# Kernel optimization log

Measured on AMD Instinct MI355X. Metric: run time of the kernel, lower is better.

## Reference

```python
"""Hybrid decoder layer with parallel head groups (Hymba-style integration).

Inputs:
  x            (BATCH, SEQ, D_MODEL) float32 residual stream
  meta_tokens  (N_META, D_MODEL) learned meta tokens, prepended to every sequence
  per-layer parameters stacked on a leading DEPTH axis
Output:
  (BATCH, SEQ, D_MODEL) residual stream after DEPTH layers, meta tokens dropped.

Each layer: sandwich RMSNorm around ONE mixer sub-layer. The normalised input
goes through one combined input projection whose columns are partitioned into
  [RG-LRU input | RG-LRU SiLU gate | Conformer GLU pre-activation (2x) | Conformer SiLU gate].
Head group A (Griffin RG-LRU, 16 heads): causal depthwise conv (width 4) ->
block-diagonal recurrence / input gates -> real-gated linear recurrence.
Head group B (Conformer conv module, 16 channel groups): GLU -> causal depthwise
conv (width 31) -> LayerNorm over channels -> swish -> pointwise projection.
Each branch output is multiplied by SiLU(gate); branches are concatenated and
mapped back by one output projection; post-RMSNorm output is added to x.
"""
import jax, jax.numpy as jnp
from jax import lax

D_MODEL = 2048
BATCH = 4
SEQ = 2048
DEPTH = 1

N_META = 16
D_MIX = D_MODEL
D_LRU = D_MIX // 2
D_CONF = D_MIX - D_LRU
LRU_HEADS = 16
LRU_HEAD_DIM = D_LRU // LRU_HEADS
LRU_CONV_WIDTH = 4
CONF_KERNEL = 31
LRU_C = 8.0
EPS = 1e-6
IN_COLS = 2 * D_LRU + 3 * D_CONF


def rms_norm(x, w):
    xf = x.astype(jnp.float32)
    var = jnp.mean(xf * xf, axis=-1, keepdims=True)
    return (xf * lax.rsqrt(var + EPS) * w.astype(jnp.float32)).astype(x.dtype)


def layer_norm(x, w, b):
    xf = x.astype(jnp.float32)
    mu = jnp.mean(xf, axis=-1, keepdims=True)
    var = jnp.mean(jnp.square(xf - mu), axis=-1, keepdims=True)
    y = (xf - mu) * lax.rsqrt(var + EPS) * w.astype(jnp.float32) + b.astype(jnp.float32)
    return y.astype(x.dtype)


def causal_depthwise_conv(x, w, b):
    k, c = w.shape
    y = lax.conv_general_dilated(
        x, w.reshape(k, 1, c).astype(x.dtype),
        window_strides=(1,), padding=[(k - 1, 0)],
        dimension_numbers=("NWC", "WIO", "NWC"),
        feature_group_count=c)
    return y + b.astype(x.dtype)


def rg_lru(x, w_a, b_a, w_x, b_x, lam):
    bsz, t, _ = x.shape
    xh = x.reshape(bsz, t, LRU_HEADS, LRU_HEAD_DIM)
    r = jax.nn.sigmoid(jnp.einsum("bthi,hij->bthj", xh, w_a).reshape(bsz, t, D_LRU) + b_a)
    i = jax.nn.sigmoid(jnp.einsum("bthi,hij->bthj", xh, w_x).reshape(bsz, t, D_LRU) + b_x)
    log_a = -LRU_C * r.astype(jnp.float32) * jax.nn.softplus(-lam.astype(jnp.float32))
    a = jnp.exp(log_a)
    mult = jnp.sqrt(-jnp.expm1(2.0 * log_a))
    u = mult * (i * x).astype(jnp.float32)

    def combine(left, right):
        a1, b1 = left
        a2, b2 = right
        return a1 * a2, a2 * b1 + b2

    _, h = lax.associative_scan(combine, (a, u), axis=1)
    return h.astype(x.dtype)


def conformer_conv(u, dw_w, dw_b, ln_w, ln_b, pw_w, pw_b):
    v = u[..., :D_CONF] * jax.nn.sigmoid(u[..., D_CONF:])
    v = causal_depthwise_conv(v, dw_w, dw_b)
    v = jax.nn.silu(layer_norm(v, ln_w, ln_b))
    return v @ pw_w + pw_b


def setup_inputs(seed: int = 0) -> dict:
    key = jax.random.key(seed)
    ks = jax.random.split(key, 24)
    f32 = jnp.float32
    n = lambda k, shape, s: jax.random.normal(k, shape, f32) * s
    x = n(ks[0], (BATCH, SEQ, D_MODEL), 1.0)
    meta_tokens = n(ks[1], (N_META, D_MODEL), 1.0)
    pre_norm_w = 1.0 + n(ks[2], (DEPTH, D_MODEL), 0.02)
    post_norm_w = 1.0 + n(ks[3], (DEPTH, D_MODEL), 0.02)
    w_in = n(ks[4], (DEPTH, D_MODEL, IN_COLS), D_MODEL ** -0.5)
    b_in = n(ks[5], (DEPTH, IN_COLS), 0.01)
    lru_conv_w = n(ks[6], (DEPTH, LRU_CONV_WIDTH, D_LRU), LRU_CONV_WIDTH ** -0.5)
    lru_conv_b = n(ks[7], (DEPTH, D_LRU), 0.01)
    w_gate_a = n(ks[8], (DEPTH, LRU_HEADS, LRU_HEAD_DIM, LRU_HEAD_DIM), LRU_HEAD_DIM ** -0.5)
    b_gate_a = n(ks[9], (DEPTH, D_LRU), 0.01)
    w_gate_x = n(ks[10], (DEPTH, LRU_HEADS, LRU_HEAD_DIM, LRU_HEAD_DIM), LRU_HEAD_DIM ** -0.5)
    b_gate_x = n(ks[11], (DEPTH, D_LRU), 0.01)
    a_c = jax.random.uniform(ks[12], (DEPTH, D_LRU), f32, 0.9, 0.999)
    a0 = a_c ** (1.0 / LRU_C)
    lru_lambda = jnp.log(a0) - jnp.log1p(-a0)
    conf_dw_w = n(ks[13], (DEPTH, CONF_KERNEL, D_CONF), CONF_KERNEL ** -0.5)
    conf_dw_b = n(ks[14], (DEPTH, D_CONF), 0.01)
    conf_ln_w = 1.0 + n(ks[15], (DEPTH, D_CONF), 0.02)
    conf_ln_b = n(ks[16], (DEPTH, D_CONF), 0.01)
    conf_pw_w = n(ks[17], (DEPTH, D_CONF, D_CONF), D_CONF ** -0.5)
    conf_pw_b = n(ks[18], (DEPTH, D_CONF), 0.01)
    w_out = n(ks[19], (DEPTH, D_MIX, D_MODEL), D_MIX ** -0.5)
    return {
        "x": x, "meta_tokens": meta_tokens,
        "pre_norm_w": pre_norm_w, "post_norm_w": post_norm_w,
        "w_in": w_in, "b_in": b_in,
        "lru_conv_w": lru_conv_w, "lru_conv_b": lru_conv_b,
        "w_gate_a": w_gate_a, "b_gate_a": b_gate_a,
        "w_gate_x": w_gate_x, "b_gate_x": b_gate_x,
        "lru_lambda": lru_lambda,
        "conf_dw_w": conf_dw_w, "conf_dw_b": conf_dw_b,
        "conf_ln_w": conf_ln_w, "conf_ln_b": conf_ln_b,
        "conf_pw_w": conf_pw_w, "conf_pw_b": conf_pw_b,
        "w_out": w_out,
    }


def reference(x, meta_tokens, pre_norm_w, post_norm_w, w_in, b_in,
              lru_conv_w, lru_conv_b, w_gate_a, b_gate_a, w_gate_x, b_gate_x,
              lru_lambda, conf_dw_w, conf_dw_b, conf_ln_w, conf_ln_b,
              conf_pw_w, conf_pw_b, w_out):
    bsz = x.shape[0]
    meta = jnp.broadcast_to(meta_tokens.astype(x.dtype)[None], (bsz, N_META, D_MODEL))
    h = jnp.concatenate([meta, x], axis=1)
    for l in range(DEPTH):
        hn = rms_norm(h, pre_norm_w[l])
        z = hn @ w_in[l] + b_in[l]
        x_lru = z[..., :D_LRU]
        g_lru = z[..., D_LRU:2 * D_LRU]
        u_conf = z[..., 2 * D_LRU:2 * D_LRU + 2 * D_CONF]
        g_conf = z[..., 2 * D_LRU + 2 * D_CONF:]
        xc = causal_depthwise_conv(x_lru, lru_conv_w[l], lru_conv_b[l])
        y_lru = rg_lru(xc, w_gate_a[l], b_gate_a[l], w_gate_x[l], b_gate_x[l],
                       lru_lambda[l]) * jax.nn.silu(g_lru)
        y_conf = conformer_conv(u_conf, conf_dw_w[l], conf_dw_b[l], conf_ln_w[l],
                                conf_ln_b[l], conf_pw_w[l], conf_pw_b[l]) * jax.nn.silu(g_conf)
        y = jnp.concatenate([y_lru, y_conf], axis=-1) @ w_out[l]
        h = h + rms_norm(y, post_norm_w[l])
    return h[:, N_META:]
```

## Files before the change

### kernel.hip

```cpp
#include <hip/hip_runtime.h>
#include <cstdio>
#include <cstdint>
#include <utility>

#define LAS __attribute__((address_space(3)))
typedef unsigned short bf16_t;
typedef short bf16x8 __attribute__((ext_vector_type(8)));
typedef float f32x4 __attribute__((ext_vector_type(4)));
typedef float f32x2 __attribute__((ext_vector_type(2)));
typedef unsigned u32x4 __attribute__((ext_vector_type(4)));
typedef unsigned u32x2 __attribute__((ext_vector_type(2)));

constexpr int DM = 2048, NBATCH = 4, SEQ = 2048, NMETA = 16, MX = NBATCH * SEQ  , MPAD = MX + 256  , NIN = 5120, DL = 1024, DC = 1024;
constexpr int ZC_XL = 0, ZC_GL = 1024, ZC_U1 = 2048, ZC_U2 = 3072, ZC_GC = 4096;
constexpr float EPS = 1e-6f;
constexpr size_t MiB = 1u << 20;
constexpr size_t WS_W1T = 1 * MiB;
constexpr size_t WS_W3T = 22 * MiB;
constexpr size_t WS_WPT = 30 * MiB;
constexpr size_t WS_HN = 32 * MiB;
constexpr size_t WS_Z = 66 * MiB;
constexpr size_t WS_VLN = 150 * MiB;
constexpr size_t WS_Y = 166 * MiB;
constexpr size_t WS_PART = 198 * MiB;
constexpr size_t WS_CARRY = 199 * MiB;
constexpr size_t WS_END = 200 * MiB;
static_assert(WS_W1T + (size_t)NIN * DM * 2 <= WS_W3T && WS_HN + (size_t)MPAD * DM * 2 <= WS_Z && WS_Z + (size_t)MPAD * NIN * 2 <= WS_VLN, "ws map");
constexpr int LDS_BYTES = 149504, L_MISC = 148480;
constexpr size_t WS_CTL = 0, CTL_BYTES = 32768;
constexpr unsigned INIT_TOKEN = 0x5EEDC0DEu;
constexpr int PROBE_SYNC = 0, PROBE_P0 = 0, PROBE_P1 = 0, PROBE_P2B = 0, PROBE_P3 = 0;

__device__ __forceinline__ unsigned cvt_pk_bf16(float lo, float hi) { unsigned r; asm volatile("v_cvt_pk_bf16_f32 %0, %1, %2" : "=v"(r) : "v"(lo), "v"(hi)); return r; }
__device__ __forceinline__ float bf_lo(unsigned w) { return __uint_as_float(w << 16); }
__device__ __forceinline__ float bf_hi(unsigned w) { return __uint_as_float(w & 0xffff0000u); }
__device__ __forceinline__ float sigm(float x) { return __builtin_amdgcn_rcpf(1.0f + __expf(-x)); }
__device__ __forceinline__ float siluf(float x) { return x * sigm(x); }


#define XB_TMO      128
#define XB_XCNT(j)  (256  + 64 * (j))
#define XB_XSUB(j)  (1280 + 64 * (j))
#define XB_XGEN(j)  (2304 + 64 * (j))
#define XB_TOP      3328
#define XB_TOPGEN   3392
#define XCD_BAR_WORDS 3456
#define XB_SPIN_CAP (1u << 18)
__device__ __forceinline__ unsigned xb_ld(unsigned* p)              { return __hip_atomic_load(p, __ATOMIC_RELAXED, __HIP_MEMORY_SCOPE_AGENT); }
__device__ __forceinline__ unsigned xb_add(unsigned* p, unsigned v) { return __hip_atomic_fetch_add(p, v, __ATOMIC_RELAXED, __HIP_MEMORY_SCOPE_AGENT); }
__device__ __forceinline__ unsigned xb_xcc_id() { return (unsigned)__builtin_amdgcn_s_getreg((3 << 11) | 20) & 0xFu; }
#define XB_SPIN(cond, bar) do { unsigned _sp = 0; while (cond) { __builtin_amdgcn_s_sleep(1); \
    if ((++_sp & 255u) == 0u) { if (xb_ld(&(bar)[XB_TMO])) break; if (_sp > XB_SPIN_CAP) { atomicAdd(&(bar)[XB_TMO], 1u); break; } } } } while (0)
struct XcdBarrier { unsigned* bar; unsigned x; volatile LAS unsigned* st; };
__device__ __forceinline__ XcdBarrier xcd_barrier_post(unsigned* bar, volatile LAS unsigned* st) {
    XcdBarrier b; b.bar = bar; b.x = xb_xcc_id(); b.st = st;
    if (threadIdx.x == 0) (void)xb_add(&bar[XB_XCNT(b.x)], 1u);
    return b;
}
__device__ __forceinline__ void xcd_barrier_complete(unsigned* bar, unsigned x, unsigned& nloc, unsigned& nx) {
    const unsigned G = gridDim.x * gridDim.y * gridDim.z;
    unsigned sum, cnt, mine, sp = 0u;
    for (;;) {
        sum = 0u; cnt = 0u; mine = 0u;
#pragma unroll
        for (unsigned j = 0; j < 16; ++j) { const unsigned c = xb_ld(&bar[XB_XCNT(j)]); sum += c; cnt += (c > 0u) ? 1u : 0u; mine = (j == x) ? c : mine; }
        if (sum == G) break;
        __builtin_amdgcn_s_sleep(1);
        if ((++sp & 255u) == 0u) { if (xb_ld(&bar[XB_TMO])) break; if (sp > XB_SPIN_CAP) { atomicAdd(&bar[XB_TMO], 1u); break; } }
    }
    nloc = mine > 0u ? mine : 1u; nx = cnt > 0u ? cnt : 1u;
}
__device__ __forceinline__ void xcd_barrier(const XcdBarrier& b) {
    asm volatile("s_waitcnt vmcnt(0)" ::: "memory");
    __syncthreads();
    if (threadIdx.x == 0) {
        unsigned* bar = b.bar;
        __builtin_amdgcn_s_waitcnt(0);
        unsigned nloc = b.st[0], nx = b.st[1];
        if (nloc == 0u) { xcd_barrier_complete(bar, b.x, nloc, nx); b.st[0] = nloc; b.st[1] = nx; }
        const unsigned old = xb_add(&bar[XB_XSUB(b.x)], 1u);
        const unsigned gen = old / nloc;
        if (old + 1u == (gen + 1u) * nloc) {
            __builtin_amdgcn_fence(__ATOMIC_RELEASE, "agent");
            asm volatile("s_waitcnt vmcnt(0)" ::: "memory");
            const unsigned og = xb_add(&bar[XB_TOP], 1u);
            const unsigned tg = og / nx;
            if (og + 1u == (tg + 1u) * nx) xb_add(&bar[XB_TOPGEN], 1u);
            else XB_SPIN(xb_ld(&bar[XB_TOPGEN]) == tg, bar);
            __builtin_amdgcn_fence(__ATOMIC_ACQUIRE, "agent");
            xb_add(&bar[XB_XGEN(b.x)], 1u);
            asm volatile("s_waitcnt vmcnt(0)" ::: "memory");
        } else {
            XB_SPIN(xb_ld(&bar[XB_XGEN(b.x)]) == gen, bar);
            __builtin_amdgcn_fence(__ATOMIC_ACQUIRE, "agent");
            asm volatile("s_waitcnt vmcnt(0)" ::: "memory");
        }
    }
    __syncthreads();
}

namespace pg8 {
#define PG8_LAS __attribute__((address_space(3)))
constexpr int BM = 256, BK = 64, HALF = 128, HTB = HALF * BK * 2, STAGE_BYTES = 8 * HTB, NXCD = 8, WGM = 8;
__host__ __device__ __forceinline__ int lds_byte(int r, int c) { const int st = (r >> 4) * 2 + (c >> 5), rr = r & 15, cc = c & 31, ob = rr * 64 + cc * 2; return st * 1024 + (ob ^ (((ob >> 9) & 1) << 5)); }
__host__ __device__ __forceinline__ void stage_rc(int b, int& R, int& C) { const int st = b / 1024, sb = b % 1024, swz = sb ^ (((sb >> 9) & 1) << 5); R = (st >> 1) * 16 + swz / 64; C = (st & 1) * 32 + (swz % 64) / 2; }
__host__ __device__ __forceinline__ int perm32(int rho) { const int n = rho >> 4, i = rho & 15; return 8 * (i >> 2) + 4 * n + (i & 3); }
struct Unit { int pm, pn; };
struct Gemm { const bf16_t* A; const bf16_t* Bt; int M, N, K; };
struct StaticOrder {
    int nM, nN, nwg, G, c, nlim;
    __host__ __device__ void init(int M, int N, int G_, int c_) { nM = M / BM; nN = N / BM; nwg = nM * nN; G = G_; c = c_; nlim = nwg; }
    __host__ __device__ bool at(long L, Unit& u) const {
        int wgid = (int)L; { const int q = nwg / NXCD, r = nwg % NXCD, xcd = wgid % NXCD, off = wgid / NXCD; wgid = (xcd < r ? xcd * (q + 1) : r * (q + 1) + (xcd - r) * q) + off; }
        const int nig = WGM * nN, gid = wgid / nig, fm = gid * WGM, gsz = (nM - fm) < WGM ? (nM - fm) : WGM;
        u.pm = fm + ((wgid % nig) % gsz); u.pn = (wgid % nig) / gsz; return true;
    }
    __host__ __device__ bool next(int i, Unit& u) const { const long L = (long)i * G + c; if (L >= nlim) return false; return at(L, u); }
    __device__ __forceinline__ void a_ready(const Unit&) const {}
    __device__ __forceinline__ void done(const Unit&) const {}
};
struct EpiZ {
    static constexpr bool PERM = true, AFTER_DRAIN = false;
    bf16_t* O; int ldc; const float* bias; int pn_off;
    template <int NAI> __device__ __forceinline__ void run(const f32x4 (&acc)[NAI][2][4][2], int rowbase, int pn_, int wr, int wc, int fr, int fq) const {
        const int row0 = rowbase + wr * 64 + fr; const int pn = pn_ + pn_off;
        const bool glu = (pn >= 8 && pn < 16);
        const int cin = wc * 32 + 8 * fq;
        const int bc0 = glu ? ZC_U1 + 128 * (pn - 8) + cin : pn * BM + cin;
        const int bc1 = glu ? ZC_U2 + 128 * (pn - 8) + cin : pn * BM + HALF + cin;
        f32x4 bv[2][2];
#pragma unroll
        for (int n = 0; n < 2; ++n) { bv[0][n] = *(const f32x4*)(bias + bc0 + 4 * n); bv[1][n] = *(const f32x4*)(bias + bc1 + 4 * n); }
        if (glu) {
#pragma unroll
            for (int ai = 0; ai < NAI; ++ai)
#pragma unroll
                for (int m = 0; m < 4; ++m) { bf16_t* rowp = O + (size_t)(row0 + ai * HALF + m * 16) * ldc + bc0;
                    const f32x4 a0 = acc[ai][0][m][0] + bv[0][0], a1 = acc[ai][0][m][1] + bv[0][1], g0 = acc[ai][1][m][0] + bv[1][0], g1 = acc[ai][1][m][1] + bv[1][1];
                    u32x4 w; w.x = cvt_pk_bf16(a0[0] * sigm(g0[0]), a0[1] * sigm(g0[1])); w.y = cvt_pk_bf16(a0[2] * sigm(g0[2]), a0[3] * sigm(g0[3]));
                    w.z = cvt_pk_bf16(a1[0] * sigm(g1[0]), a1[1] * sigm(g1[1])); w.w = cvt_pk_bf16(a1[2] * sigm(g1[2]), a1[3] * sigm(g1[3]));
                    *(u32x4*)rowp = w; }
        } else {
#pragma unroll
            for (int ai = 0; ai < NAI; ++ai)
#pragma unroll
                for (int m = 0; m < 4; ++m) { bf16_t* rowp = O + (size_t)(row0 + ai * HALF + m * 16) * ldc + bc0;
#pragma unroll
                    for (int bj = 0; bj < 2; ++bj) { const f32x4 v0 = acc[ai][bj][m][0] + bv[bj][0], v1 = acc[ai][bj][m][1] + bv[bj][1];
                        u32x4 w; w.x = cvt_pk_bf16(v0[0], v0[1]); w.y = cvt_pk_bf16(v0[2], v0[3]); w.z = cvt_pk_bf16(v1[0], v1[1]); w.w = cvt_pk_bf16(v1[2], v1[3]);
                        *(u32x4*)(rowp + bj * HALF) = w; } }
        }
    }
};
struct EpiPW {
    static constexpr bool PERM = true, AFTER_DRAIN = false;
    bf16_t* Y; const bf16_t* Z; const float* bias;
    template <int NAI> __device__ __forceinline__ void run(const f32x4 (&acc)[NAI][2][4][2], int rowbase, int pn, int wr, int wc, int fr, int fq) const {
        const int row0 = rowbase + wr * 64 + fr; const int col0 = pn * BM + wc * 32 + 8 * fq;
        f32x4 bv[2][2];
#pragma unroll
        for (int bj = 0; bj < 2; ++bj)
#pragma unroll
            for (int n = 0; n < 2; ++n) bv[bj][n] = *(const f32x4*)(bias + col0 + bj * HALF + 4 * n);
#pragma unroll
        for (int ai = 0; ai < NAI; ++ai)
#pragma unroll
            for (int m = 0; m < 4; ++m) { const size_t row = (size_t)(row0 + ai * HALF + m * 16);
#pragma unroll
                for (int bj = 0; bj < 2; ++bj) { const f32x4 v0 = acc[ai][bj][m][0] + bv[bj][0], v1 = acc[ai][bj][m][1] + bv[bj][1];
                    const u32x4 g = *(const u32x4*)(Z + row * NIN + ZC_GC + col0 + bj * HALF);
                    u32x4 w;
                    w.x = cvt_pk_bf16(v0[0] * siluf(bf_lo(g.x)), v0[1] * siluf(bf_hi(g.x)));
                    w.y = cvt_pk_bf16(v0[2] * siluf(bf_lo(g.y)), v0[3] * siluf(bf_hi(g.y)));
                    w.z = cvt_pk_bf16(v1[0] * siluf(bf_lo(g.z)), v1[1] * siluf(bf_hi(g.z)));
                    w.w = cvt_pk_bf16(v1[2] * siluf(bf_lo(g.w)), v1[3] * siluf(bf_hi(g.w)));
                    *(u32x4*)(Y + row * DM + DL + col0 + bj * HALF) = w; } }
    }
};
struct EpiOut {
    static constexpr bool PERM = false, AFTER_DRAIN = true;
    const float* x; float* out; const float* pw; float* part; unsigned* cnt;
    __device__ __forceinline__ void fused(f32x4 (&acc)[2][2][4][2], const Unit& u, int wr, int wc, int fr, int fq, PG8_LAS unsigned char* lds, int wid, int lane) const {
        PG8_LAS float* P = (PG8_LAS float*)lds;
        PG8_LAS float* S = (PG8_LAS float*)(lds + 8192);
#pragma unroll
        for (int ai = 0; ai < 2; ++ai)
#pragma unroll
            for (int m = 0; m < 4; ++m) { float s = 0.f;
#pragma unroll
                for (int bj = 0; bj < 2; ++bj)
#pragma unroll
                    for (int n = 0; n < 2; ++n) { const f32x4 v = acc[ai][bj][m][n]; s += (v[0] * v[0] + v[1] * v[1]) + (v[2] * v[2] + v[3] * v[3]); }
                s += __shfl_xor(s, 16); s += __shfl_xor(s, 32);
                if (fq == 0) P[(ai * HALF + wr * 64 + m * 16 + fr) * 4 + wc] = s; }
        __syncthreads();
        const int tid = wid * 64 + lane;
        if (tid < 256) { const float t = (P[tid * 4 + 0] + P[tid * 4 + 1]) + (P[tid * 4 + 2] + P[tid * 4 + 3]); __hip_atomic_store(part + (size_t)(u.pm * BM + tid) * 8 + u.pn, t, __ATOMIC_RELAXED, __HIP_MEMORY_SCOPE_AGENT);
            asm volatile("s_waitcnt vmcnt(0)" ::: "memory");
            if (lane == 0) __hip_atomic_fetch_add(cnt + 64 * u.pm, 1u, __ATOMIC_RELAXED, __HIP_MEMORY_SCOPE_AGENT); }
        PG8_LAS float* T = (PG8_LAS float*)(lds + 9216);
        constexpr int TS = 260;
        const size_t gbase = (size_t)(u.pm * BM) * DM + (size_t)u.pn * BM + 4 * lane;
        f32x4 xr[16];
        f32x4 xr2[16];
        if (wid != 0) {
#pragma unroll
            for (int rr = 0; rr < 16; ++rr) xr[rr] = __builtin_nontemporal_load((const f32x4*)(x + gbase + (size_t)(wid * 16 + rr) * DM));
        }
#pragma unroll
        for (int m = 0; m < 4; ++m)
#pragma unroll
            for (int bj = 0; bj < 2; ++bj)
#pragma unroll
                for (int n = 0; n < 2; ++n) *(PG8_LAS f32x4*)(T + (wr * 64 + m * 16 + fr) * TS + bj * HALF + wc * 32 + n * 16 + 4 * fq) = acc[0][bj][m][n];
        if (wid != 0) {
#pragma unroll
            for (int rr = 0; rr < 16; ++rr) xr2[rr] = __builtin_nontemporal_load((const f32x4*)(x + gbase + (size_t)(HALF + wid * 16 + rr) * DM));
        }
        if (wid == 0) {
            unsigned sp = 0;
            while ((unsigned)__builtin_amdgcn_readfirstlane(__hip_atomic_load(cnt + 64 * u.pm, __ATOMIC_RELAXED, __HIP_MEMORY_SCOPE_AGENT)) < 32u) { __builtin_amdgcn_s_sleep(2); if (++sp > (1u << 22)) break; }
            __builtin_amdgcn_fence(__ATOMIC_ACQUIRE, "agent");
            asm volatile("s_waitcnt vmcnt(0)" ::: "memory");
#pragma unroll
            for (int rr = 0; rr < 16; ++rr) { xr[rr] = __builtin_nontemporal_load((const f32x4*)(x + gbase + (size_t)(rr) * DM)); xr2[rr] = __builtin_nontemporal_load((const f32x4*)(x + gbase + (size_t)(HALF + rr) * DM)); }
        }
        __syncthreads();
        if (tid < 256) { const float* pp = part + (size_t)(u.pm * BM + tid) * 8; float t = 0.f;
#pragma unroll
            for (int k = 0; k < 8; ++k) t += __hip_atomic_load(pp + k, __ATOMIC_RELAXED, __HIP_MEMORY_SCOPE_AGENT);
            S[tid] = 1.0f / sqrtf(t * (1.0f / (float)DM) + EPS); }
        const f32x4 wv = *(const f32x4*)(pw + u.pn * BM + 4 * lane);
#pragma unroll
        for (int ai = 0; ai < 2; ++ai) {
            if (ai == 1) {
                __syncthreads();
#pragma unroll
                for (int m = 0; m < 4; ++m)
#pragma unroll
                    for (int bj = 0; bj < 2; ++bj)
#pragma unroll
                        for (int n = 0; n < 2; ++n) *(PG8_LAS f32x4*)(T + (wr * 64 + m * 16 + fr) * TS + bj * HALF + wc * 32 + n * 16 + 4 * fq) = acc[1][bj][m][n];
            }
            __syncthreads();
#pragma unroll
            for (int rr = 0; rr < 16; ++rr) { const int rl = wid * 16 + rr; const float rs = S[ai * HALF + rl];
                const f32x4 y = *(const PG8_LAS f32x4*)(T + rl * TS + 4 * lane);
                const f32x4 o = (ai == 0 ? xr[rr] : xr2[rr]) + y * rs * wv;
                __builtin_nontemporal_store(o, (f32x4*)(out + gbase + (size_t)(ai * HALF + rl) * DM)); }
        }
    }
};

template <class Epi, class Sched, bool ALIGN_EPI = false>
__device__ __forceinline__ void gemm_phase(PG8_LAS unsigned char* lds, const Gemm g, const Sched& S, const Epi& E) {
    int tid = threadIdx.x; asm volatile("" : "+v"(tid));
    const int wid = __builtin_amdgcn_readfirstlane(tid >> 6), lane = tid & 63, wr = wid >> 2, wc = wid & 3, fr = lane & 15, fq = lane >> 4;
    const int K = g.K, nt = K / BK;
    unsigned voffA[2], voffB[2];
#pragma unroll
    for (int i = 0; i < 2; ++i) { int R, C; stage_rc(tid * 16 + i * 8192, R, C); const int Rb = Epi::PERM ? ((R & ~31) + perm32(R & 31)) : R;
        voffA[i] = (unsigned)(R * K + C) * 2u; voffB[i] = (unsigned)(Rb * K + C) * 2u; }
    const size_t kstep = (size_t)(BK * 2);
    const size_t hstep = (size_t)HALF * K * 2;
    const size_t tstep = 2 * hstep;
    const unsigned ldsw = (unsigned)wid * 1024u;
    const int aoff = lds_byte(wr * 64 + fr, fq * 8), boff = lds_byte(wc * 32 + fr, fq * 8);
#define PG8_SA(b, h) (((b) * 2 + (h)) * HTB)
#define PG8_SB(b, h) ((4 + (b) * 2 + (h)) * HTB)
#define PG8_STAGE(bufoff, gbase, voff) do { _Pragma("unroll") for (int _i = 0; _i < 2; ++_i) \
        __builtin_amdgcn_global_load_lds((const unsigned*)((const char*)(gbase) + (voff)[_i]), (PG8_LAS unsigned*)(lds + (bufoff) + ldsw + _i * 8192), 16, 0, 0); } while (0)
#define PG8_LDA(dst, b, h) do { _Pragma("unroll") for (int m = 0; m < 4; ++m) _Pragma("unroll") for (int k = 0; k < 2; ++k) dst[m][k] = *(const PG8_LAS bf16x8*)(lds + PG8_SA(b, h) + aoff + m * 2048 + k * 1024); } while (0)
#define PG8_LDB(dst, b, h) do { _Pragma("unroll") for (int n = 0; n < 2; ++n) _Pragma("unroll") for (int k = 0; k < 2; ++k) dst[n][k] = *(const PG8_LAS bf16x8*)(lds + PG8_SB(b, h) + boff + n * 2048 + k * 1024); } while (0)
#define PG8_MMA(ai, bj, At, Bt) do { __builtin_amdgcn_s_setprio(1); _Pragma("unroll") for (int m = 0; m < 4; ++m) _Pragma("unroll") for (int n = 0; n < 2; ++n) _Pragma("unroll") for (int k = 0; k < 2; ++k) \
        acc[ai][bj][m][n] = __builtin_amdgcn_mfma_f32_16x16x32_bf16(Bt[n][k], At[m][k], acc[ai][bj][m][n], 0, 0, 0); __builtin_amdgcn_s_setprio(0); } while (0)
#define PG8_WAIT_V(n) asm volatile("s_waitcnt vmcnt(" #n ")" ::: "memory")
#define PG8_WAIT_L(n) asm volatile("s_waitcnt lgkmcnt(" #n ")" ::: "memory")
#define PG8_BAR __builtin_amdgcn_s_barrier()
#define PG8_SCHED __builtin_amdgcn_sched_barrier(0)
    Unit cur, nxt; int ui = 0;
    if (!S.next(0, cur)) return;
    f32x4 acc[2][2][4][2];
#pragma unroll
    for (int a = 0; a < 2; ++a)
#pragma unroll
        for (int b = 0; b < 2; ++b)
#pragma unroll
            for (int m = 0; m < 4; ++m)
#pragma unroll
                for (int n = 0; n < 2; ++n) acc[a][b][m][n] = (f32x4){0.f, 0.f, 0.f, 0.f};
    bf16x8 At[4][2], B0[2][2], B1[2][2];
    const char* cA = (const char*)g.A + (size_t)cur.pm * tstep; const char* cB = (const char*)g.Bt + (size_t)cur.pn * tstep;
    S.a_ready(cur);
    PG8_STAGE(PG8_SB(0, 0), cB, voffB); PG8_STAGE(PG8_SB(0, 1), cB + hstep, voffB); PG8_STAGE(PG8_SA(0, 0), cA, voffA); PG8_STAGE(PG8_SA(0, 1), cA + hstep, voffA);
    if (wr == 1) PG8_BAR;
    PG8_WAIT_V(2); PG8_BAR;
    PG8_STAGE(PG8_SB(1, 0), cB + kstep, voffB); PG8_STAGE(PG8_SA(1, 0), cA + kstep, voffA); PG8_STAGE(PG8_SB(1, 1), cB + hstep + kstep, voffB);
    PG8_WAIT_V(6); PG8_BAR;
    for (;;) {
        const bool has_next = S.next(ui + 1, nxt);
        const char* nA = has_next ? (const char*)g.A + (size_t)nxt.pm * tstep : cA; const char* nB = has_next ? (const char*)g.Bt + (size_t)nxt.pn * tstep : cB;
        for (int t = 0; t < nt; t += 2) {
            const bool last = (t == nt - 2);
            const char* a1 = cA + (size_t)(t + 1) * kstep;
            const char* a2 = last ? nA : cA + (size_t)(t + 2) * kstep; const char* b2 = last ? nB : cB + (size_t)(t + 2) * kstep;
            const char* a3 = a2 + kstep; const char* b3 = b2 + kstep;
            if (last && has_next) S.a_ready(nxt);
            PG8_LDB(B0, 0, 0); PG8_LDB(B1, 0, 1); PG8_SCHED; PG8_LDA(At, 0, 0); PG8_STAGE(PG8_SA(1, 1), a1 + hstep, voffA);
            PG8_WAIT_V(8); PG8_WAIT_L(0); PG8_BAR; PG8_MMA(0, 0, At, B0); PG8_MMA(0, 1, At, B1); PG8_BAR; PG8_SCHED;
            PG8_LDA(At, 0, 1); PG8_STAGE(PG8_SB(0, 0), b2, voffB); PG8_STAGE(PG8_SB(0, 1), b2 + hstep, voffB); PG8_STAGE(PG8_SA(0, 0), a2, voffA);
            PG8_WAIT_V(8); PG8_WAIT_L(0); PG8_BAR; PG8_MMA(1, 0, At, B0); PG8_MMA(1, 1, At, B1); PG8_BAR; PG8_SCHED;
            PG8_LDB(B0, 1, 0); PG8_LDB(B1, 1, 1); PG8_SCHED; PG8_LDA(At, 1, 0); PG8_STAGE(PG8_SA(0, 1), a2 + hstep, voffA);
            PG8_WAIT_V(8); PG8_WAIT_L(0); PG8_BAR; PG8_MMA(0, 0, At, B0); PG8_MMA(0, 1, At, B1); PG8_BAR; PG8_SCHED;
            PG8_LDA(At, 1, 1); PG8_STAGE(PG8_SB(1, 0), b3, voffB); PG8_STAGE(PG8_SB(1, 1), b3 + hstep, voffB); PG8_STAGE(PG8_SA(1, 0), a3, voffA);
            PG8_WAIT_V(8); PG8_WAIT_L(0); PG8_BAR; PG8_MMA(1, 0, At, B0); PG8_MMA(1, 1, At, B1); PG8_BAR; PG8_SCHED;
        }
        if constexpr (ALIGN_EPI) { if (wr == 0) PG8_BAR; }
        if constexpr (!Epi::AFTER_DRAIN) { E.template run<2>(acc, cur.pm * BM, cur.pn, wr, wc, fr, fq); S.done(cur); }
        if (!has_next) break;
#pragma unroll
        for (int a = 0; a < 2; ++a)
#pragma unroll
            for (int b = 0; b < 2; ++b)
#pragma unroll
                for (int m = 0; m < 4; ++m)
// ... 219 lines not shown
            const float a = __builtin_amdgcn_exp2f(c4[2] * rr);
            const float x2 = c4[3] * rr;
            float om_p = -x2 * __builtin_fmaf(x2, 0.5f, 1.0f), om_b = __builtin_fmaf(-a, a, 1.0f); asm volatile("" : "+v"(om_p), "+v"(om_b));
            const float om = x2 > -2e-3f ? om_p : om_b;
            const float mult = __builtin_amdgcn_sqrtf(om); const float u = mult * ii * xcv;
            if (j == 0) { p[0] = a; hh[0] = u; } else { p[j] = p[j - 1] * a; hh[j] = hh[j - 1] * a + u; } }
        float EP = cP[ct], EH = cH[ct];
#pragma unroll
        for (int q = 0; q < 3; ++q) { float tp = __shfl(p[3], r + 16 * q), th = __shfl(hh[3], r + 16 * q); tp = q < kq ? tp : 1.0f; th = q < kq ? th : 0.0f; EH = EH * tp + th; EP = EP * tp; }
        if (STASH) {
#pragma unroll
            for (int j = 0; j < 4; ++j) { sH[ct][j] = EH * p[j] + hh[j]; sP[ct][j] = EP * p[j]; } }
        const float tP = EP * p[3], tH = EH * p[3] + hh[3];
        cP[ct] = __shfl(tP, r + 48); cH[ct] = __shfl(tH, r + 48);
        if (ct & 1) __builtin_amdgcn_sched_barrier(0);
    }
    __builtin_amdgcn_wave_barrier();
}

__device__ __forceinline__ void lru_fill_tables(const Args& A, int uh, LAS unsigned char* lds, int tid) {
    for (int f = tid; f < 1024; f += 512) { const int l = f & 63, ks = (f >> 6) & 1, ct = (f >> 7) & 3, gsel = f >> 9; const int n = l & 15, kq = l >> 4;
        const float* wsrc = (gsel ? A.wgx : A.wga) + (size_t)uh * 4096 + (size_t)(32 * ks + 8 * kq) * 64 + 16 * ct + n;
        u32x4 p; p.x = cvt_pk_bf16(wsrc[0], wsrc[64]); p.y = cvt_pk_bf16(wsrc[128], wsrc[192]); p.z = cvt_pk_bf16(wsrc[256], wsrc[320]); p.w = cvt_pk_bf16(wsrc[384], wsrc[448]);
        *(LAS u32x4*)(lds + L_WL + ((gsel * 4 + ct) * 2 + ks) * 1024 + l * 16) = p; }
    if (tid < 320) { const int k = tid >> 6, c = tid & 63; ((LAS float*)(lds + L_CW))[tid] = k < 4 ? A.lcw[k * DL + 64 * uh + c] : A.lcb[64 * uh + c]; }
    if (tid < 64) { const int c = 64 * uh + tid; const float lm = A.lam[c]; const float sp = (-lm > 20.f) ? -lm : log1pf(__expf(-lm));
        *(LAS f32x4*)(lds + L_CST + tid * 16) = (f32x4){-1.44269504f * A.bga[c], -1.44269504f * A.bgx[c], -8.0f * sp * 1.44269504f, -16.0f * sp}; }
}

__global__ void __launch_bounds__(512, 2) mega(Args A) {
    extern __shared__ __attribute__((aligned(16))) unsigned char lds_raw[];
    LAS unsigned char* lds = (LAS unsigned char*)lds_raw;
    unsigned* const bwords = (unsigned*)(A.ws + WS_CTL) + 1024;
    unsigned* const iflag = (unsigned*)(A.ws + WS_CTL); unsigned* const idone = iflag + 64; unsigned* const pcnt = iflag + 8192;
    if (threadIdx.x < 2) ((volatile LAS unsigned*)(lds + L_MISC))[threadIdx.x] = 0u;
    if (blockIdx.x == 0 && threadIdx.x < 64) {
        const int l = threadIdx.x;
        if (l < 16) { __hip_atomic_store(&bwords[XB_XCNT(l)], 0u, __ATOMIC_RELAXED, __HIP_MEMORY_SCOPE_AGENT); __hip_atomic_store(&bwords[XB_XSUB(l)], 0u, __ATOMIC_RELAXED, __HIP_MEMORY_SCOPE_AGENT);
                      __hip_atomic_store(&bwords[XB_XGEN(l)], 0u, __ATOMIC_RELAXED, __HIP_MEMORY_SCOPE_AGENT); }
        if (l == 16) __hip_atomic_store(&bwords[XB_TOP], 0u, __ATOMIC_RELAXED, __HIP_MEMORY_SCOPE_AGENT);
        if (l == 17) __hip_atomic_store(&bwords[XB_TOPGEN], 0u, __ATOMIC_RELAXED, __HIP_MEMORY_SCOPE_AGENT);
        if (l == 18) __hip_atomic_store(&bwords[XB_TMO], 0u, __ATOMIC_RELAXED, __HIP_MEMORY_SCOPE_AGENT);
        if (l == 19) __hip_atomic_store(idone, 0u, __ATOMIC_RELAXED, __HIP_MEMORY_SCOPE_AGENT);
        if (l >= 32) __hip_atomic_store(pcnt + 64 * (l - 32), 0u, __ATOMIC_RELAXED, __HIP_MEMORY_SCOPE_AGENT);
        asm volatile("s_waitcnt vmcnt(0)" ::: "memory");
        __builtin_amdgcn_fence(__ATOMIC_RELEASE, "agent");
        asm volatile("s_waitcnt vmcnt(0)" ::: "memory");
        if (l == 0) __hip_atomic_store(iflag, INIT_TOKEN, __ATOMIC_RELEASE, __HIP_MEMORY_SCOPE_AGENT);
    }
    __syncthreads();
    const int G = gridDim.x, bx = blockIdx.x;
#define PHASE_IDS() int tid = threadIdx.x; asm volatile("" : "+v"(tid)); const int lane = tid & 63, wid = __builtin_amdgcn_readfirstlane(tid >> 6); (void)lane; (void)wid
    unsigned char* ws = A.ws;
    bf16_t* W1T = (bf16_t*)(ws + WS_W1T); bf16_t* W3T = (bf16_t*)(ws + WS_W3T); bf16_t* WPT = (bf16_t*)(ws + WS_WPT);
    bf16_t* HN = (bf16_t*)(ws + WS_HN); bf16_t* Z = (bf16_t*)(ws + WS_Z); bf16_t* VLN = (bf16_t*)(ws + WS_VLN); bf16_t* Y = (bf16_t*)(ws + WS_Y);
    float* PART = (float*)(ws + WS_PART); f32x2* CARRY = (f32x2*)(ws + WS_CARRY); float* HMETA = (float*)(ws + WS_CARRY + 512 * 1024);

    for (int rep = 0; rep <= PROBE_P0; ++rep) {
        PHASE_IDS();
        LAS float* scr = (LAS float*)(lds + wid * 8448);
        const int gw = bx * 8 + wid, NGW = G * 8;
        constexpr int I1 = (DM / 64) * (NIN / 32);
        for (int it = gw; it < I1; it += NGW) p0_transpose_item<true>(A.w_in, DM, NIN, W1T, scr, it, lane);
        for (int m = gw; m < MX + NMETA; m += NGW) {
            u32x2* o8 = (u32x2*)(HN + (size_t)m * DM) + lane;
            if (m >= MX + NMETA) {
#pragma unroll
                for (int j = 0; j < 8; ++j) o8[64 * j] = (u32x2){0u, 0u};
                continue; }
            const float* src = m < MX ? A.x + (size_t)m * DM : A.meta + (size_t)(m - MX) * DM;
            const f32x4* s4 = (const f32x4*)src + lane; f32x4 v[8]; float ss = 0.f;
#pragma unroll
            for (int j = 0; j < 8; ++j) { v[j] = __builtin_nontemporal_load(s4 + 64 * j); ss += (v[j][0] * v[j][0] + v[j][1] * v[j][1]) + (v[j][2] * v[j][2] + v[j][3] * v[j][3]); }
            const float rstd = 1.0f / sqrtf(wave_sum(ss) * (1.0f / DM) + EPS);
            const f32x4* w4 = (const f32x4*)A.pre_w + lane;
#pragma unroll
            for (int j = 0; j < 8; ++j) { const f32x4 w = w4[64 * j]; o8[64 * j] = (u32x2){cvt_pk_bf16(v[j][0] * rstd * w[0], v[j][1] * rstd * w[1]), cvt_pk_bf16(v[j][2] * rstd * w[2], v[j][3] * rstd * w[3])}; }
        }
    }
    if (threadIdx.x == 0) { unsigned sp = 0; while (__hip_atomic_load(iflag, __ATOMIC_RELAXED, __HIP_MEMORY_SCOPE_AGENT) != INIT_TOKEN) { __builtin_amdgcn_s_sleep(2); if (++sp > (1u << 22)) break; }
        __builtin_amdgcn_fence(__ATOMIC_ACQUIRE, "agent"); }
    __syncthreads();
    const XcdBarrier gbar = xcd_barrier_post(bwords, (volatile LAS unsigned*)(lds + L_MISC));
    xcd_barrier(gbar);
    for (int rep = 0; rep < PROBE_SYNC; ++rep) xcd_barrier(gbar);

    for (int rep = 0; rep <= PROBE_P1; ++rep) {
        {
            PHASE_IDS();
            const int r = lane & 15, kq = lane >> 4; const int job = bx; const bool glu = job >= 192;
            int n1, n2 = 0;
            if (!glu) n1 = 16 * job < ZC_U1 ? 16 * job : 16 * job + 2048;
            else { const int ch0 = 16 * (job - 192); n1 = ZC_U1 + 256 * (ch0 >> 7) + (ch0 & 127); n2 = n1 + 128; }
            const bf16_t* ap = HN + (size_t)(MX + r) * DM + 8 * kq + 256 * wid;
            const bf16_t* bp1 = W1T + (size_t)(n1 + r) * DM + 8 * kq + 256 * wid; const bf16_t* bp2 = W1T + (size_t)(n2 + r) * DM + 8 * kq + 256 * wid;
            f32x4 c1 = (f32x4){0.f, 0.f, 0.f, 0.f}, c2 = (f32x4){0.f, 0.f, 0.f, 0.f};
            const int mch = 16 * (job - 192) + r;
            const float mb1 = glu ? A.b_in[ZC_U1 + mch] : A.b_in[n1 + r], mb2 = glu ? A.b_in[ZC_U2 + mch] : 0.f;
            if (job < 256) {
#pragma unroll
                for (int ks = 0; ks < 8; ++ks) { const bf16x8 av = *(const bf16x8*)(ap + 32 * ks); const bf16x8 b1 = *(const bf16x8*)(bp1 + 32 * ks);
                    c1 = __builtin_amdgcn_mfma_f32_16x16x32_bf16(av, b1, c1, 0, 0, 0);
                    if (glu) { const bf16x8 b2 = *(const bf16x8*)(bp2 + 32 * ks); c2 = __builtin_amdgcn_mfma_f32_16x16x32_bf16(av, b2, c2, 0, 0, 0); } }
                LAS f32x4* red = (LAS f32x4*)lds;
                red[(wid * 2 + 0) * 64 + lane] = c1; red[(wid * 2 + 1) * 64 + lane] = c2;
            }
            __syncthreads();
            if (job < 256 && wid == 0) { const LAS f32x4* red = (const LAS f32x4*)lds; f32x4 t1 = red[lane], t2 = red[64 + lane];
#pragma unroll
                for (int w = 1; w < 8; ++w) { t1 += red[(w * 2 + 0) * 64 + lane]; t2 += red[(w * 2 + 1) * 64 + lane]; }
                if (!glu) { const float bb = mb1;
#pragma unroll
                    for (int j = 0; j < 4; ++j) Z[(size_t)(MX + 4 * kq + j) * NIN + n1 + r] = (bf16_t)(cvt_pk_bf16(t1[j] + bb, 0.f) & 0xffffu); }
                else { const int ch = mch; const float b1 = mb1, b2 = mb2;
#pragma unroll
                    for (int j = 0; j < 4; ++j) Z[(size_t)(MX + 4 * kq + j) * NIN + ZC_U1 + ch] = (bf16_t)(cvt_pk_bf16((t1[j] + b1) * sigm(t2[j] + b2), 0.f) & 0xffffu); } }
            __syncthreads();
        }
        { pg8::EpiZ E{Z, NIN, A.b_in, 0}; pg8::StaticOrder S; S.init(MX, ZC_GC, G, bx);
          pg8::Gemm g{HN, W1T, MX, ZC_GC, DM}; pg8::gemm_phase<pg8::EpiZ, pg8::StaticOrder, true>(lds, g, S, E); }
    }
    xcd_barrier(gbar);

    if (2 * (MX / 256) * ((NIN - ZC_GC) / 256) == G) {
        if (bx < G / 2) { pg8::EpiZ E{Z, NIN, A.b_in, ZC_GC / 256}; pg8::StaticOrder S; S.init(MX, NIN - ZC_GC, G / 2, bx);
            pg8::Gemm g{HN, W1T + (size_t)ZC_GC * DM, MX, NIN - ZC_GC, DM}; pg8::gemm_phase<pg8::EpiZ, pg8::StaticOrder, true>(lds, g, S, E); }
        else { { const int j = bx - G / 2, t = (j & 7) * (G / 16) + (j >> 3);
                 for (int ti = t; ti < MX / 32; ti += G / 2) conf_tile(A, Z, VLN, lds, ti); }
            if (bx - G / 2 < 16) { PHASE_IDS(); const int mh = bx - G / 2;
                lru_fill_tables(A, mh, lds, tid);
                __syncthreads();
                if (wid == 0) { float cP[4] = {1.f, 1.f, 1.f, 1.f}, cH[4] = {0.f, 0.f, 0.f, 0.f}; float dH[4][4], dP[4][4];
                    lru_mtile<false, false>(Z, 0, mh, 0, lds, lds, lds + L_XT, lane, cP, cH, dH, dP);
                    if (lane < 16) {
#pragma unroll
                        for (int ct = 0; ct < 4; ++ct) HMETA[mh * 64 + 16 * ct + lane] = cH[ct]; } }
                __syncthreads(); }
            else { PHASE_IDS();
                LAS float* scr = (LAS float*)(lds + wid * 8448);
                const int gw = (bx - G / 2 - 16) * 8 + wid, NGW = (G / 2 - 16) * 8;
                constexpr int I3 = (DM / 64) * (DM / 32), IP = (DC / 64) * (DC / 32);
                for (int it = gw; it < I3 + IP; it += NGW) { if (it < I3) p0_transpose_item<false>(A.w_out, DM, DM, W3T, scr, it, lane); else p0_transpose_item<false>(A.cpw, DC, DC, WPT, scr, it - I3, lane); } } }
    } else {
        { pg8::EpiZ E{Z, NIN, A.b_in, ZC_GC / 256}; pg8::StaticOrder S; S.init(MX, NIN - ZC_GC, G, bx);
          pg8::Gemm g{HN, W1T + (size_t)ZC_GC * DM, MX, NIN - ZC_GC, DM}; pg8::gemm_phase<pg8::EpiZ, pg8::StaticOrder, true>(lds, g, S, E); }
        for (int ti = bx; ti < MX / 32; ti += G) conf_tile(A, Z, VLN, lds, ti);
    }
    __syncthreads();

    const int ub = bx >> 6, uh = (bx >> 2) & 15, uq = bx & 3;
    float sH[4][4][4], sP[4][4][4];
    for (int rep = 0; rep <= PROBE_P2B; ++rep) {
        if (rep) __syncthreads();
        PHASE_IDS();
        { u32x4 tv[9];
#pragma unroll
          for (int it = 0; it < 9; ++it) { const int idx = tid + 512 * it; const int row = idx >> 3, c = idx & 7; tv[it] = (u32x4){0u, 0u, 0u, 0u};
              if (idx < XS_ROWS * 8) tv[it] = *(const u32x4*)(zrow(Z, ub, NMETA + 512 * uq - 3 + row) + ZC_XL + 64 * uh + 8 * c); }
#pragma unroll
          for (int it = 0; it < 9; ++it) { const int idx = tid + 512 * it; const int row = idx >> 3, c = idx & 7;
              if (idx < XS_ROWS * 8) *(LAS u32x4*)(lds + L_XS + row * XS_STRIDE + c * 16) = tv[it]; } }
        lru_fill_tables(A, uh, lds, tid);
        __syncthreads();
        LAS unsigned char* xt = lds + L_XT + wid * XT_BYTES;
        float cP[4] = {1.f, 1.f, 1.f, 1.f}, cH[4] = {0.f, 0.f, 0.f, 0.f};
        const int hb0 = NMETA + 512 * uq + 64 * wid;
#pragma unroll
        for (int mt = 0; mt < 4; ++mt) lru_mtile<true, true>(Z, ub, uh, hb0 + 16 * mt, lds + L_XS + (64 * wid + 16 * mt) * XS_STRIDE, lds, xt, lane, cP, cH, sH[mt], sP[mt]);
        LAS f32x2* wt = (LAS f32x2*)(lds + L_WT);
        if (lane < 16) {
#pragma unroll
            for (int ct = 0; ct < 4; ++ct) wt[wid * 64 + 16 * ct + lane] = (f32x2){cP[ct], cH[ct]}; }
        __syncthreads();
        if (tid < 64) { float P = 1.f, H = 0.f;
#pragma unroll
            for (int w = 0; w < 8; ++w) { const f32x2 t = wt[w * 64 + tid]; H = H * t.x + t.y; P = P * t.x; }
            CARRY[((ub * 16 + uh) * 4 + uq) * 64 + tid] = (f32x2){P, H}; }
    }
    xcd_barrier(gbar);

    {
        PHASE_IDS();
        const LAS f32x2* wt = (const LAS f32x2*)(lds + L_WT);
        LAS unsigned char* yt = lds + L_YT + wid * YT_BYTES;
        const int r = lane & 15, kq = lane >> 4;
#pragma unroll
        for (int ct = 0; ct < 4; ++ct) { const int c = 16 * ct + r; float hin = HMETA[uh * 64 + c];
            for (int q = 0; q < uq; ++q) { const f32x2 t = CARRY[((ub * 16 + uh) * 4 + q) * 64 + c]; hin = hin * t.x + t.y; }
            for (int w = 0; w < wid; ++w) { const f32x2 t = wt[w * 64 + c]; hin = hin * t.x + t.y; }
#pragma unroll
            for (int mt = 0; mt < 4; ++mt)
#pragma unroll
                for (int j = 0; j < 4; ++j) { const float hv = sH[mt][ct][j] + sP[mt][ct][j] * hin;
                    *(LAS unsigned short*)(yt + (16 * mt + 4 * kq + j) * YT_STRIDE + c * 2) = (unsigned short)(cvt_pk_bf16(hv, 0.f) & 0xffffu); } }
        asm volatile("s_waitcnt lgkmcnt(0)" ::: "memory");
        __builtin_amdgcn_wave_barrier();
#pragma unroll
        for (int i = 0; i < 8; ++i) { const int piece = lane + 64 * i, tl = piece >> 3, c8 = piece & 7;
            const u32x4 hv = *(const LAS u32x4*)(yt + tl * YT_STRIDE + c8 * 16);
            const size_t row = (size_t)ub * SEQ + 512 * uq + 64 * wid + tl;
            const u32x4 g = *(const u32x4*)(Z + row * NIN + ZC_GL + 64 * uh + 8 * c8);
            u32x4 o;
            o.x = cvt_pk_bf16(bf_lo(hv.x) * siluf(bf_lo(g.x)), bf_hi(hv.x) * siluf(bf_hi(g.x)));
            o.y = cvt_pk_bf16(bf_lo(hv.y) * siluf(bf_lo(g.y)), bf_hi(hv.y) * siluf(bf_hi(g.y)));
            o.z = cvt_pk_bf16(bf_lo(hv.z) * siluf(bf_lo(g.z)), bf_hi(hv.z) * siluf(bf_hi(g.z)));
            o.w = cvt_pk_bf16(bf_lo(hv.w) * siluf(bf_lo(g.w)), bf_hi(hv.w) * siluf(bf_hi(g.w)));
            *(u32x4*)(Y + row * DM + 64 * uh + 8 * c8) = o; }
    }
    __syncthreads();

    for (int rep = 0; rep <= PROBE_P3; ++rep) {
        pg8::EpiPW E{Y, Z, A.cpb};
        pg8::StaticOrder S; S.init(MX, DC, G, bx);
        if (2 * S.nwg == G) { pg8::Unit u; S.at((bx & 7) + 8 * (bx >> 4), u); const int rowbase = u.pm * 256 + 128 * ((bx >> 3) & 1);
            pg8::gemm_half_phase<pg8::EpiPW>(lds, VLN + (size_t)rowbase * DC, WPT + (size_t)u.pn * 256 * DC, DC, rowbase, u.pn, E); }
        else { pg8::Gemm g{VLN, WPT, MX, DC, DC}; pg8::gemm_phase<pg8::EpiPW, pg8::StaticOrder, true>(lds, g, S, E); }
    }
    xcd_barrier(gbar);

    {
        pg8::Gemm g{Y, W3T, MX, DM, DM}; pg8::StaticOrder S; S.init(MX, DM, G, bx);
        pg8::EpiOut E{A.x, A.out, A.post_w, PART, pcnt};
        pg8::gemm_phase<pg8::EpiOut, pg8::StaticOrder, false>(lds, g, S, E);
    }
    __syncthreads();
    if (threadIdx.x == 0) { const unsigned old = __hip_atomic_fetch_add(idone, 1u, __ATOMIC_RELAXED, __HIP_MEMORY_SCOPE_AGENT); if (old + 1u == (unsigned)G) __hip_atomic_store(iflag, 0u, __ATOMIC_RELAXED, __HIP_MEMORY_SCOPE_AGENT); }
}

extern "C" void kernel_launch(void* const* d_in, const int* in_sizes, int n_in, void* d_out, int out_size, void* d_ws, size_t ws_size, hipStream_t stream) {
    static int grid = 0;
    if (grid == 0) {
        if (n_in != 20 || out_size != MX * DM || ws_size < WS_END) { fprintf(stderr, "kernel_launch: unexpected problem shape (n_in %d out %d ws %zu)\n", n_in, out_size, ws_size); grid = -1; return; }
        int dev = 0, cus = 0, per_cu = 0;
        hipGetDevice(&dev); hipDeviceGetAttribute(&cus, hipDeviceAttributeMultiprocessorCount, dev);
        if (hipFuncSetAttribute((const void*)mega, hipFuncAttributeMaxDynamicSharedMemorySize, LDS_BYTES) != hipSuccess) { fprintf(stderr, "kernel_launch: hipFuncSetAttribute failed\n"); grid = -1; return; }
        hipOccupancyMaxActiveBlocksPerMultiprocessor(&per_cu, (const void*)mega, 512, LDS_BYTES);
        if (cus * per_cu < 256) { fprintf(stderr, "kernel_launch: need 256 resident workgroups, device offers %d x %d\n", cus, per_cu); grid = -1; return; }
        grid = 256;
    }
    if (grid < 0) return;
    Args a{};
    const float** ap = (const float**)&a;
    for (int i = 0; i < 20; ++i) ap[i] = (const float*)d_in[i];
    a.out = (float*)d_out; a.ws = (unsigned char*)d_ws;
    void* args[] = {&a};
    hipError_t e = hipLaunchCooperativeKernel((const void*)mega, dim3(grid), dim3(512), args, LDS_BYTES, stream);
    if (e != hipSuccess) fprintf(stderr, "cooperative launch failed: %s\n", hipGetErrorString(e));
}
```

Baseline: 337.8 us.

## Split grid barrier into arrive/wait phases and simplify epilogue x prefetch

Splits the cross-XCD grid barrier into separate arrive and wait halves keyed by a generation count. The last arriver now bumps every XCD's generation counter directly, dropping one spin level. Blocks doing the gate GEMM in the split phase arrive before their work and wait only after it, so barrier latency overlaps compute. The output epilogue now has all waves, wave 0 included, prefetch x before the spin wait, and the second-half prefetch is interleaved with the LDS staging; the probe repeat barriers and some hoisted bias loads are also removed.

```diff
diff --git a/kernel.hip b/kernel.hip
--- a/kernel.hip
+++ b/kernel.hip
@@ -70,7 +70,7 @@
     }
     nloc = mine > 0u ? mine : 1u; nx = cnt > 0u ? cnt : 1u;
 }
-__device__ __forceinline__ void xcd_barrier(const XcdBarrier& b) {
+__device__ __forceinline__ void xcd_barrier_arrive(const XcdBarrier& b) {
     asm volatile("s_waitcnt vmcnt(0)" ::: "memory");
     __syncthreads();
     if (threadIdx.x == 0) {
@@ -85,19 +85,23 @@
             asm volatile("s_waitcnt vmcnt(0)" ::: "memory");
             const unsigned og = xb_add(&bar[XB_TOP], 1u);
             const unsigned tg = og / nx;
-            if (og + 1u == (tg + 1u) * nx) xb_add(&bar[XB_TOPGEN], 1u);
-            else XB_SPIN(xb_ld(&bar[XB_TOPGEN]) == tg, bar);
-            __builtin_amdgcn_fence(__ATOMIC_ACQUIRE, "agent");
-            xb_add(&bar[XB_XGEN(b.x)], 1u);
-            asm volatile("s_waitcnt vmcnt(0)" ::: "memory");
-        } else {
-            XB_SPIN(xb_ld(&bar[XB_XGEN(b.x)]) == gen, bar);
-            __builtin_amdgcn_fence(__ATOMIC_ACQUIRE, "agent");
-            asm volatile("s_waitcnt vmcnt(0)" ::: "memory");
+            if (og + 1u == (tg + 1u) * nx) {
+#pragma unroll
+                for (int j = 0; j < 16; ++j) (void)__hip_atomic_fetch_add(&bar[XB_XGEN(j)], 1u, __ATOMIC_RELAXED, __HIP_MEMORY_SCOPE_AGENT);
+            }
         }
     }
-    __syncthreads();
-}
+}
+__device__ __forceinline__ void xcd_barrier_wait(const XcdBarrier& b, unsigned k) {
+    if (threadIdx.x == 0) {
+        unsigned* bar = b.bar;
+        XB_SPIN((int)(xb_ld(&bar[XB_XGEN(b.x)]) - k) < 0, bar);
+        __builtin_amdgcn_fence(__ATOMIC_ACQUIRE, "agent");
+        asm volatile("s_waitcnt vmcnt(0)" ::: "memory");
+    }
+    __syncthreads();
+}
+__device__ __forceinline__ void xcd_barrier(const XcdBarrier& b, unsigned k) { xcd_barrier_arrive(b); xcd_barrier_wait(b, k); }
 
 namespace pg8 {
 #define PG8_LAS __attribute__((address_space(3)))
@@ -202,28 +206,13 @@
         constexpr int TS = 260;
         const size_t gbase = (size_t)(u.pm * BM) * DM + (size_t)u.pn * BM + 4 * lane;
         f32x4 xr[16];
-        f32x4 xr2[16];
-        if (wid != 0) {
-#pragma unroll
-            for (int rr = 0; rr < 16; ++rr) xr[rr] = __builtin_nontemporal_load((const f32x4*)(x + gbase + (size_t)(wid * 16 + rr) * DM));
-        }
-#pragma unroll
-        for (int m = 0; m < 4; ++m)
-#pragma unroll
-            for (int bj = 0; bj < 2; ++bj)
-#pragma unroll
-                for (int n = 0; n < 2; ++n) *(PG8_LAS f32x4*)(T + (wr * 64 + m * 16 + fr) * TS + bj * HALF + wc * 32 + n * 16 + 4 * fq) = acc[0][bj][m][n];
-        if (wid != 0) {
-#pragma unroll
-            for (int rr = 0; rr < 16; ++rr) xr2[rr] = __builtin_nontemporal_load((const f32x4*)(x + gbase + (size_t)(HALF + wid * 16 + rr) * DM));
-        }
+#pragma unroll
+        for (int rr = 0; rr < 16; ++rr) xr[rr] = __builtin_nontemporal_load((const f32x4*)(x + gbase + (size_t)(wid * 16 + rr) * DM));
         if (wid == 0) {
             unsigned sp = 0;
             while ((unsigned)__builtin_amdgcn_readfirstlane(__hip_atomic_load(cnt + 64 * u.pm, __ATOMIC_RELAXED, __HIP_MEMORY_SCOPE_AGENT)) < 32u) { __builtin_amdgcn_s_sleep(2); if (++sp > (1u << 22)) break; }
             __builtin_amdgcn_fence(__ATOMIC_ACQUIRE, "agent");
             asm volatile("s_waitcnt vmcnt(0)" ::: "memory");
-#pragma unroll
-            for (int rr = 0; rr < 16; ++rr) { xr[rr] = __builtin_nontemporal_load((const f32x4*)(x + gbase + (size_t)(rr) * DM)); xr2[rr] = __builtin_nontemporal_load((const f32x4*)(x + gbase + (size_t)(HALF + rr) * DM)); }
         }
         __syncthreads();
         if (tid < 256) { const float* pp = part + (size_t)(u.pm * BM + tid) * 8; float t = 0.f;
@@ -231,16 +220,19 @@
             for (int k = 0; k < 8; ++k) t += __hip_atomic_load(pp + k, __ATOMIC_RELAXED, __HIP_MEMORY_SCOPE_AGENT);
             S[tid] = 1.0f / sqrtf(t * (1.0f / (float)DM) + EPS); }
         const f32x4 wv = *(const f32x4*)(pw + u.pn * BM + 4 * lane);
+        f32x4 xr2[16];
 #pragma unroll
         for (int ai = 0; ai < 2; ++ai) {
-            if (ai == 1) {
-                __syncthreads();
-#pragma unroll
-                for (int m = 0; m < 4; ++m)
-#pragma unroll
-                    for (int bj = 0; bj < 2; ++bj)
-#pragma unroll
-                        for (int n = 0; n < 2; ++n) *(PG8_LAS f32x4*)(T + (wr * 64 + m * 16 + fr) * TS + bj * HALF + wc * 32 + n * 16 + 4 * fq) = acc[1][bj][m][n];
+            if (ai == 1) __syncthreads();
+#pragma unroll
+            for (int m = 0; m < 4; ++m)
+#pragma unroll
+                for (int bj = 0; bj < 2; ++bj)
+#pragma unroll
+                    for (int n = 0; n < 2; ++n) *(PG8_LAS f32x4*)(T + (wr * 64 + m * 16 + fr) * TS + bj * HALF + wc * 32 + n * 16 + 4 * fq) = acc[ai][bj][m][n];
+            if (ai == 0) {
+#pragma unroll
+                for (int rr = 0; rr < 16; ++rr) xr2[rr] = __builtin_nontemporal_load((const f32x4*)(x + gbase + (size_t)(HALF + wid * 16 + rr) * DM));
             }
             __syncthreads();
 #pragma unroll
@@ -626,8 +618,7 @@
         __builtin_amdgcn_fence(__ATOMIC_ACQUIRE, "agent"); }
     __syncthreads();
     const XcdBarrier gbar = xcd_barrier_post(bwords, (volatile LAS unsigned*)(lds + L_MISC));
-    xcd_barrier(gbar);
-    for (int rep = 0; rep < PROBE_SYNC; ++rep) xcd_barrier(gbar);
+    xcd_barrier(gbar, 1u);
 
     for (int rep = 0; rep <= PROBE_P1; ++rep) {
         {
@@ -639,8 +630,6 @@
             const bf16_t* ap = HN + (size_t)(MX + r) * DM + 8 * kq + 256 * wid;
             const bf16_t* bp1 = W1T + (size_t)(n1 + r) * DM + 8 * kq + 256 * wid; const bf16_t* bp2 = W1T + (size_t)(n2 + r) * DM + 8 * kq + 256 * wid;
             f32x4 c1 = (f32x4){0.f, 0.f, 0.f, 0.f}, c2 = (f32x4){0.f, 0.f, 0.f, 0.f};
-            const int mch = 16 * (job - 192) + r;
-            const float mb1 = glu ? A.b_in[ZC_U1 + mch] : A.b_in[n1 + r], mb2 = glu ? A.b_in[ZC_U2 + mch] : 0.f;
             if (job < 256) {
 #pragma unroll
                 for (int ks = 0; ks < 8; ++ks) { const bf16x8 av = *(const bf16x8*)(ap + 32 * ks); const bf16x8 b1 = *(const bf16x8*)(bp1 + 32 * ks);
@@ -653,10 +642,10 @@
             if (job < 256 && wid == 0) { const LAS f32x4* red = (const LAS f32x4*)lds; f32x4 t1 = red[lane], t2 = red[64 + lane];
 #pragma unroll
                 for (int w = 1; w < 8; ++w) { t1 += red[(w * 2 + 0) * 64 + lane]; t2 += red[(w * 2 + 1) * 64 + lane]; }
-                if (!glu) { const float bb = mb1;
+                if (!glu) { const float bb = A.b_in[n1 + r];
 #pragma unroll
                     for (int j = 0; j < 4; ++j) Z[(size_t)(MX + 4 * kq + j) * NIN + n1 + r] = (bf16_t)(cvt_pk_bf16(t1[j] + bb, 0.f) & 0xffffu); }
-                else { const int ch = mch; const float b1 = mb1, b2 = mb2;
+                else { const int ch = 16 * (job - 192) + r; const float b1 = A.b_in[ZC_U1 + ch], b2 = A.b_in[ZC_U2 + ch];
 #pragma unroll
                     for (int j = 0; j < 4; ++j) Z[(size_t)(MX + 4 * kq + j) * NIN + ZC_U1 + ch] = (bf16_t)(cvt_pk_bf16((t1[j] + b1) * sigm(t2[j] + b2), 0.f) & 0xffffu); } }
             __syncthreads();
@@ -664,11 +653,13 @@
         { pg8::EpiZ E{Z, NIN, A.b_in, 0}; pg8::StaticOrder S; S.init(MX, ZC_GC, G, bx);
           pg8::Gemm g{HN, W1T, MX, ZC_GC, DM}; pg8::gemm_phase<pg8::EpiZ, pg8::StaticOrder, true>(lds, g, S, E); }
     }
-    xcd_barrier(gbar);
+    const bool split2 = (2 * (MX / 256) * ((NIN - ZC_GC) / 256) == G) && bx < G / 2;
+    if (split2) xcd_barrier_arrive(gbar); else xcd_barrier(gbar, 2u);
 
     if (2 * (MX / 256) * ((NIN - ZC_GC) / 256) == G) {
         if (bx < G / 2) { pg8::EpiZ E{Z, NIN, A.b_in, ZC_GC / 256}; pg8::StaticOrder S; S.init(MX, NIN - ZC_GC, G / 2, bx);
-            pg8::Gemm g{HN, W1T + (size_t)ZC_GC * DM, MX, NIN - ZC_GC, DM}; pg8::gemm_phase<pg8::EpiZ, pg8::StaticOrder, true>(lds, g, S, E); }
+            pg8::Gemm g{HN, W1T + (size_t)ZC_GC * DM, MX, NIN - ZC_GC, DM}; pg8::gemm_phase<pg8::EpiZ, pg8::StaticOrder, true>(lds, g, S, E);
+            xcd_barrier_wait(gbar, 2u); }
         else { { const int j = bx - G / 2, t = (j & 7) * (G / 16) + (j >> 3);
                  for (int ti = t; ti < MX / 32; ti += G / 2) conf_tile(A, Z, VLN, lds, ti); }
             if (bx - G / 2 < 16) { PHASE_IDS(); const int mh = bx - G / 2;
@@ -721,7 +712,7 @@
             for (int w = 0; w < 8; ++w) { const f32x2 t = wt[w * 64 + tid]; H = H * t.x + t.y; P = P * t.x; }
             CARRY[((ub * 16 + uh) * 4 + uq) * 64 + tid] = (f32x2){P, H}; }
     }
-    xcd_barrier(gbar);
+    xcd_barrier(gbar, 3u);
 
     {
         PHASE_IDS();
@@ -760,7 +751,7 @@
             pg8::gemm_half_phase<pg8::EpiPW>(lds, VLN + (size_t)rowbase * DC, WPT + (size_t)u.pn * 256 * DC, DC, rowbase, u.pn, E); }
         else { pg8::Gemm g{VLN, WPT, MX, DC, DC}; pg8::gemm_phase<pg8::EpiPW, pg8::StaticOrder, true>(lds, g, S, E); }
     }
-    xcd_barrier(gbar);
+    xcd_barrier(gbar, 4u);
 
     {
         pg8::Gemm g{Y, W3T, MX, DM, DM}; pg8::StaticOrder S; S.init(MX, DM, G, bx);
```

Result: no change. 334.7 us, median of 2 (-0.9%).
